# Kernel optimization log

Hardware: AMD Instinct MI355X
Metric: run time of the kernel (lower is better)

## Reference

```python
"""Hybrid interleaved decoder trunk: DEPTH layers with alternating token mixers.

Layer i (i even): forgetting attention (FoX). Layer i (i odd): dilated sliding-window
attention with three (window, dilation) head groups merged by softmax denominators.
Every layer is a Conformer-style macaron: half-step SwiGLU -> token mixer -> half-step
SwiGLU. Each sub-layer has pre-RMSNorm plus adaLN shift/scale/gate from the conditioning c.

Inputs:  x (BATCH, SEQ, D_MODEL) f32, c (BATCH, D_MODEL) f32, positions (BATCH, SEQ) int32,
         plus per-layer parameters.
Output:  (BATCH, SEQ, D_MODEL).
"""
import jax, jax.numpy as jnp
from jax import lax

D_MODEL = 1024
BATCH = 8
SEQ = 4096
DEPTH = 4

N_MIXERS = 2
HEAD_DIM = 64
FOX_HEADS = D_MODEL // HEAD_DIM
DIL_HEADS = D_MODEL // HEAD_DIM
DIL_CONFIGS = ((128, 1), (512, 4), (2048, 16))
N_DIL_GROUPS = len(DIL_CONFIGS)
ROPE_THETA = 500000.0
ROPE_DIM = HEAD_DIM // 4
D_FF = 2816
Q_BLOCK = 128
EPS = 1e-6
MACARON_WEIGHT = 0.5
N_SUBLAYERS = 3
N_FOX_LAYERS = (DEPTH + 1) // 2
N_DIL_LAYERS = DEPTH // 2
FOX_IN = 3 * FOX_HEADS * HEAD_DIM + FOX_HEADS
DIL_IN = N_DIL_GROUPS * 3 * DIL_HEADS * HEAD_DIM


def rms_norm(x, g):
    xf = x.astype(jnp.float32)
    y = xf * lax.rsqrt(jnp.mean(xf * xf, axis=-1, keepdims=True) + EPS)
    return (y * g.astype(jnp.float32)).astype(x.dtype)


def modulate(h, shift, scale):
    return h * (1.0 + scale[:, None, :]) + shift[:, None, :]


def swiglu(h, w_gate, w_up, w_down):
    return (jax.nn.silu(h @ w_gate) * (h @ w_up)) @ w_down


def rope_tables(positions):
    half = ROPE_DIM // 2
    inv_freq = ROPE_THETA ** (-(jnp.arange(half, dtype=jnp.float32) * 2.0 / ROPE_DIM))
    ang = positions.astype(jnp.float32)[..., None] * inv_freq
    return jnp.cos(ang)[:, :, None, :], jnp.sin(ang)[:, :, None, :]


def apply_rope(x, cos, sin):
    half = ROPE_DIM // 2
    xr = x[..., :ROPE_DIM].astype(jnp.float32)
    x1, x2 = xr[..., :half], xr[..., half:]
    rot = jnp.concatenate([x1 * cos - x2 * sin, x2 * cos + x1 * sin], axis=-1).astype(x.dtype)
    return jnp.concatenate([rot, x[..., ROPE_DIM:]], axis=-1)


def fox_attention(h, w_in, b_f, q_gain, k_gain, w_out):
    """Forgetting attention: causal softmax with logit[t,s] += sum_{s<j<=t} log f_j, QK-norm, no rotary."""
    B, S, _ = h.shape
    H, hd = FOX_HEADS, HEAD_DIM
    proj = h @ w_in
    qkv = proj[..., : 3 * H * hd].reshape(B, S, 3, H, hd)
    f_logit = proj[..., 3 * H * hd:].astype(jnp.float32) + b_f.astype(jnp.float32)
    q = rms_norm(qkv[:, :, 0], q_gain).transpose(0, 2, 1, 3)
    k = rms_norm(qkv[:, :, 1], k_gain).transpose(0, 2, 1, 3)
    v = qkv[:, :, 2].transpose(0, 2, 1, 3)
    cum = jnp.cumsum(jax.nn.log_sigmoid(f_logit), axis=1).transpose(0, 2, 1)
    scale = hd ** -0.5
    outs = []
    for blk in range(S // Q_BLOCK):
        q0 = blk * Q_BLOCK
        kv_len = q0 + Q_BLOCK
        logits = jnp.einsum("bhqd,bhkd->bhqk", q[:, :, q0:kv_len], k[:, :, :kv_len]).astype(jnp.float32) * scale
        logits = logits + cum[:, :, q0:kv_len, None] - cum[:, :, None, :kv_len]
        q_idx = q0 + jnp.arange(Q_BLOCK)
        k_idx = jnp.arange(kv_len)
        mask = k_idx[None, :] <= q_idx[:, None]
        logits = jnp.where(mask[None, None], logits, -jnp.inf)
        p = jax.nn.softmax(logits, axis=-1).astype(v.dtype)
        outs.append(jnp.einsum("bhqk,bhkd->bhqd", p, v[:, :, :kv_len]))
    o = jnp.concatenate(outs, axis=2).transpose(0, 2, 1, 3).reshape(B, S, H * hd)
    return o @ w_out


def dilated_group(q, k, v, window, dilation):
    """Causal dilated window: query t attends t, t-d, t-2d, ..., t-window (keys gathered by stride).
    Returns output (B,S,H,hd) and log softmax denominator (B,S,H)."""
    B, S, H, hd = q.shape
    n_keys = window // dilation + 1
    offsets = dilation * jnp.arange(n_keys)
    scale = hd ** -0.5

    def block_fn(q0):
        qb = lax.dynamic_slice_in_dim(q, q0, Q_BLOCK, axis=1)
        t = q0 + jnp.arange(Q_BLOCK)
        idx = t[:, None] - offsets[None, :]
        valid = idx >= 0
        idx_c = jnp.maximum(idx, 0)
        kb = jnp.take(k, idx_c, axis=1)
        vb = jnp.take(v, idx_c, axis=1)
        logits = jnp.einsum("bqhd,bqkhd->bhqk", qb, kb).astype(jnp.float32) * scale
        logits = jnp.where(valid[None, None], logits, -jnp.inf)
        lse = jax.nn.logsumexp(logits, axis=-1)
        p = jnp.exp(logits - lse[..., None]).astype(v.dtype)
        ob = jnp.einsum("bhqk,bqkhd->bqhd", p, vb)
        return ob, lse

    starts = jnp.arange(S // Q_BLOCK) * Q_BLOCK
    o, lse = lax.map(block_fn, starts)
    o = o.transpose(1, 0, 2, 3, 4).reshape(B, S, H, hd)
    lse = lse.transpose(1, 0, 3, 2).reshape(B, S, H)
    return o, lse


def dilated_attention(h, cos, sin, w_in, q_gain, k_gain, w_out):
    """LongNet-style mixture of dilations; groups merged per head slot by softmax denominators."""
    B, S, _ = h.shape
    H, hd = DIL_HEADS, HEAD_DIM
    proj = (h @ w_in).reshape(B, S, N_DIL_GROUPS, 3, H, hd)
    outs, lses = [], []
    for g, (window, dilation) in enumerate(DIL_CONFIGS):
        q = apply_rope(rms_norm(proj[:, :, g, 0], q_gain[g]), cos, sin)
        k = apply_rope(rms_norm(proj[:, :, g, 1], k_gain[g]), cos, sin)
        o, lse = dilated_group(q, k, proj[:, :, g, 2], window, dilation)
        outs.append(o)
        lses.append(lse)
    alpha = jax.nn.softmax(jnp.stack(lses, axis=0), axis=0)
    o = jnp.sum(alpha[..., None] * jnp.stack(outs, axis=0).astype(jnp.float32), axis=0).astype(h.dtype)
    return o.reshape(B, S, H * hd) @ w_out


def setup_inputs(seed: int = 0) -> dict:
    key = jax.random.key(seed)
    ks = jax.random.split(key, 20)
    D = D_MODEL
    nrm = jax.random.normal
    x = nrm(ks[0], (BATCH, SEQ, D), jnp.float32)
    c = nrm(ks[1], (BATCH, D), jnp.float32)
    offs = jax.random.randint(ks[2], (BATCH, 1), 0, 4096, dtype=jnp.int32)
    positions = (offs + jnp.arange(SEQ, dtype=jnp.int32)[None, :]).astype(jnp.int32)
    mod_w = nrm(ks[3], (DEPTH, D, N_SUBLAYERS * 3 * D), jnp.float32) * (0.5 * D ** -0.5)
    mod_b = nrm(ks[4], (DEPTH, N_SUBLAYERS * 3 * D), jnp.float32) * 0.01
    norm_g = 1.0 + 0.02 * nrm(ks[5], (DEPTH, N_SUBLAYERS, D), jnp.float32)
    ffn_w_gate = nrm(ks[6], (DEPTH, 2, D, D_FF), jnp.float32) * D ** -0.5
    ffn_w_up = nrm(ks[7], (DEPTH, 2, D, D_FF), jnp.float32) * D ** -0.5
    ffn_w_down = nrm(ks[8], (DEPTH, 2, D_FF, D), jnp.float32) * D_FF ** -0.5
    fox_w_in = nrm(ks[9], (N_FOX_LAYERS, D, FOX_IN), jnp.float32) * D ** -0.5
    fox_b_f = jax.random.uniform(ks[10], (N_FOX_LAYERS, FOX_HEADS), jnp.float32, 1.0, 6.0)
    fox_q_g = 1.0 + 0.02 * nrm(ks[11], (N_FOX_LAYERS, HEAD_DIM), jnp.float32)
    fox_k_g = 1.0 + 0.02 * nrm(ks[12], (N_FOX_LAYERS, HEAD_DIM), jnp.float32)
    fox_w_out = nrm(ks[13], (N_FOX_LAYERS, FOX_HEADS * HEAD_DIM, D), jnp.float32) * (FOX_HEADS * HEAD_DIM) ** -0.5
    dil_w_in = nrm(ks[14], (N_DIL_LAYERS, D, DIL_IN), jnp.float32) * D ** -0.5
    dil_q_g = 1.0 + 0.02 * nrm(ks[15], (N_DIL_LAYERS, N_DIL_GROUPS, HEAD_DIM), jnp.float32)
    dil_k_g = 1.0 + 0.02 * nrm(ks[16], (N_DIL_LAYERS, N_DIL_GROUPS, HEAD_DIM), jnp.float32)
    dil_w_out = nrm(ks[17], (N_DIL_LAYERS, DIL_HEADS * HEAD_DIM, D), jnp.float32) * (DIL_HEADS * HEAD_DIM) ** -0.5
    return {"x": x, "c": c, "positions": positions, "mod_w": mod_w, "mod_b": mod_b,
            "norm_g": norm_g, "ffn_w_gate": ffn_w_gate, "ffn_w_up": ffn_w_up,
            "ffn_w_down": ffn_w_down, "fox_w_in": fox_w_in, "fox_b_f": fox_b_f,
            "fox_q_g": fox_q_g, "fox_k_g": fox_k_g, "fox_w_out": fox_w_out,
            "dil_w_in": dil_w_in, "dil_q_g": dil_q_g, "dil_k_g": dil_k_g, "dil_w_out": dil_w_out}


def reference(x, c, positions, mod_w, mod_b, norm_g, ffn_w_gate, ffn_w_up, ffn_w_down,
              fox_w_in, fox_b_f, fox_q_g, fox_k_g, fox_w_out,
              dil_w_in, dil_q_g, dil_k_g, dil_w_out):
    B = x.shape[0]
    D = x.shape[-1]
    cos, sin = rope_tables(positions)
    c_act = jax.nn.silu(c)
    for i in range(DEPTH):
        mod = (c_act @ mod_w[i] + mod_b[i]).reshape(B, N_SUBLAYERS, 3, D)
        shift, scale, gate = mod[:, :, 0], mod[:, :, 1], mod[:, :, 2]
        h = modulate(rms_norm(x, norm_g[i, 0]), shift[:, 0], scale[:, 0])
        x = x + MACARON_WEIGHT * gate[:, 0, None, :] * swiglu(h, ffn_w_gate[i, 0], ffn_w_up[i, 0], ffn_w_down[i, 0])
        h = modulate(rms_norm(x, norm_g[i, 1]), shift[:, 1], scale[:, 1])
        j = i // N_MIXERS
        if i % N_MIXERS == 0:
            y = fox_attention(h, fox_w_in[j], fox_b_f[j], fox_q_g[j], fox_k_g[j], fox_w_out[j])
        else:
            y = dilated_attention(h, cos, sin, dil_w_in[j], dil_q_g[j], dil_k_g[j], dil_w_out[j])
        x = x + gate[:, 1, None, :] * y
        h = modulate(rms_norm(x, norm_g[i, 2]), shift[:, 2], scale[:, 2])
        x = x + MACARON_WEIGHT * gate[:, 2, None, :] * swiglu(h, ffn_w_gate[i, 1], ffn_w_up[i, 1], ffn_w_down[i, 1])
    return x
```

## Files before the change

kernel.hip:

```cpp
#include <hip/hip_runtime.h>
#include <hip/hip_cooperative_groups.h>
#include <hip/hip_bf16.h>
#include <cstdio>
#include <cstdint>
#include <cmath>
namespace cg = cooperative_groups;
namespace pg8 {
#define PG8_LAS __attribute__((address_space(3)))
typedef unsigned short bf16_t;
typedef short bf16x8 __attribute__((ext_vector_type(8)));
typedef float f32x4 __attribute__((ext_vector_type(4)));
typedef unsigned u32x4 __attribute__((ext_vector_type(4)));
constexpr int BM = 256, BK = 64, HALF = 128, HTB = HALF * BK * 2  , STAGE_BYTES = 8 * HTB, NXCD = 8, WGM = 8;

__host__ __device__ __forceinline__ int lds_byte(int r, int c) { const int st = (r >> 4) * 2 + (c >> 5), rr = r & 15, cc = c & 31, ob = rr * 64 + cc * 2; return st * 1024 + (ob ^ (((ob >> 9) & 1) << 5)); }
__host__ __device__ __forceinline__ void stage_rc(int b, int& R, int& C) { const int st = b / 1024, sb = b % 1024, swz = sb ^ (((sb >> 9) & 1) << 5); R = (st >> 1) * 16 + swz / 64; C = (st & 1) * 32 + (swz % 64) / 2; }
__host__ __device__ __forceinline__ int perm32(int rho) { const int n = rho >> 4, i = rho & 15; return 8 * (i >> 2) + 4 * n + (i & 3); }

struct Unit { int pm, pn; };
struct Gemm { const bf16_t* A; const bf16_t* Bt; int M, N, K; };

struct StaticOrder {
    int nM, nN, nwg, G, c;
    __host__ __device__ void init(int M, int N, int G_, int c_) { nM = M / BM; nN = N / BM; nwg = nM * nN; G = G_; c = c_; }
// ... 25 lines not shown
                float v[8];
#pragma unroll
                for (int n = 0; n < 2; ++n)
#pragma unroll
                    for (int e = 0; e < 4; ++e) {
                        const float g = acc[ai][0][m][n][e], up = acc[ai][1][m][n][e];
                        const float s = __builtin_amdgcn_rcpf(1.0f + __builtin_amdgcn_exp2f(-1.4426950408889634f * g));
                        v[n * 4 + e] = g * s * up;
                    }
                u32x4 w; w.x = cvt_pk_bf16(v[0], v[1]); w.y = cvt_pk_bf16(v[2], v[3]); w.z = cvt_pk_bf16(v[4], v[5]); w.w = cvt_pk_bf16(v[6], v[7]);
                *(u32x4*)rowp = w;
            }
    }
};

struct EpiResid {
    static constexpr bool PERM = true, AFTER_DRAIN = false;
    const float* xin; float* xout; const float* coef;
    __device__ __forceinline__ void operator()(const f32x4 (&acc)[2][2][4][2], const Unit& u, int wr, int wc, int fr, int fq) const {
        const int row0 = u.pm * BM + wr * 64 + fr, col0 = u.pn * BM + wc * 32 + 8 * fq;
        const float* cf = coef + (size_t)(u.pm >> 4) * P_MODN + col0;
        f32x4 cv[2][2];
#pragma unroll
        for (int bj = 0; bj < 2; ++bj)
#pragma unroll
            for (int n = 0; n < 2; ++n) cv[bj][n] = *(const f32x4*)(cf + bj * HALF + n * 4);
#pragma unroll
        for (int ai = 0; ai < 2; ++ai)
#pragma unroll
            for (int m = 0; m < 4; ++m) {
                const size_t off = (size_t)(row0 + ai * HALF + m * 16) * P_DM + col0;
#pragma unroll
                for (int bj = 0; bj < 2; ++bj)
#pragma unroll
                    for (int n = 0; n < 2; ++n) {
                        const f32x4 xi = *(const f32x4*)(xin + off + bj * HALF + n * 4);
                        *(f32x4*)(xout + off + bj * HALF + n * 4) = xi + cv[bj][n] * acc[ai][bj][m][n];
                    }
            }
    }
};

struct EpiQKV {
    static constexpr bool PERM = true, AFTER_DRAIN = false;
    bf16_t* out; int fox; const float* qg; const float* kg; const float* cs; const float* sn;
    __device__ __forceinline__ void operator()(const f32x4 (&acc)[2][2][4][2], const Unit& u, int wr, int wc, int fr, int fq) const {
        int which, colbase, pitch; bf16_t* base; const float* gq; const float* gk;
        if (fox) { which = u.pn >> 2; base = out + (size_t)which * ((size_t)P_MT * P_DM); pitch = P_DM; colbase = (u.pn & 3) * 256; gq = qg; gk = kg; }
        else { const int grp = u.pn / 12; which = (u.pn % 12) >> 2; base = out; pitch = 9216; colbase = u.pn * 256; gq = qg + grp * 64; gk = kg + grp * 64; }
        const int row0 = u.pm * BM + wr * 64 + fr;
        const int cw = colbase + wc * 64 + 8 * fq;
        if (which == 2) {
#pragma unroll
            for (int ai = 0; ai < 2; ++ai)
// ... 2 lines not shown
                    bf16_t* rowp = base + (size_t)(row0 + ai * HALF + m * 16) * pitch + cw;
#pragma unroll
                    for (int bj = 0; bj < 2; ++bj) {
                        const f32x4 v0 = acc[ai][bj][m][0], v1 = acc[ai][bj][m][1];
                        u32x4 w; w.x = cvt_pk_bf16(v0[0], v0[1]); w.y = cvt_pk_bf16(v0[2], v0[3]); w.z = cvt_pk_bf16(v1[0], v1[1]); w.w = cvt_pk_bf16(v1[2], v1[3]);
                        *(u32x4*)(rowp + bj * 32) = w;
                    }
                }
        } else {
            const float* gp = (which == 0) ? gq : gk; const float osc = (which == 0) ? P_C2 : 1.0f;
            f32x4 gv[2][2];
#pragma unroll
            for (int bj = 0; bj < 2; ++bj)
#pragma unroll
                for (int n = 0; n < 2; ++n) gv[bj][n] = *(const f32x4*)(gp + 32 * bj + 8 * fq + 4 * n) * osc;
#pragma unroll
            for (int ai = 0; ai < 2; ++ai)
#pragma unroll
                for (int m = 0; m < 4; ++m) {
                    const int row = row0 + ai * HALF + m * 16;
                    f32x4 v[2][2]; float ss = 0.f;
#pragma unroll
                    for (int bj = 0; bj < 2; ++bj)
#pragma unroll
                        for (int n = 0; n < 2; ++n) { v[bj][n] = acc[ai][bj][m][n]; const f32x4 t = v[bj][n] * v[bj][n]; ss += (t[0] + t[1]) + (t[2] + t[3]); }
                    ss += __shfl_xor(ss, 16); ss += __shfl_xor(ss, 32);
                    const float rstd = 1.0f / sqrtf(ss * (1.0f / 64.0f) + 1e-6f);
#pragma unroll
                    for (int bj = 0; bj < 2; ++bj)
#pragma unroll
                        for (int n = 0; n < 2; ++n) v[bj][n] = v[bj][n] * rstd * gv[bj][n];
                    if (!fox) {
#pragma unroll
                        for (int n = 0; n < 2; ++n) {
                            const f32x4 c = *(const f32x4*)(cs + (size_t)row * 8 + 4 * n), s = *(const f32x4*)(sn + (size_t)row * 8 + 4 * n);
                            f32x4 oth;
#pragma unroll
                            for (int e = 0; e < 4; ++e) oth[e] = __shfl_xor(v[0][n][e], 16);
                            const f32x4 r0 = v[0][n] * c - oth * s, r1 = v[0][n] * c + oth * s;
                            v[0][n] = (fq == 0) ? r0 : ((fq == 1) ? r1 : v[0][n]);
                        }
                    }
                    bf16_t* rowp = base + (size_t)row * pitch + cw;
#pragma unroll
                    for (int bj = 0; bj < 2; ++bj) {
                        const f32x4 v0 = v[bj][0], v1 = v[bj][1];
                        u32x4 w; w.x = cvt_pk_bf16(v0[0], v0[1]); w.y = cvt_pk_bf16(v0[2], v0[3]); w.z = cvt_pk_bf16(v1[0], v1[1]); w.w = cvt_pk_bf16(v1[2], v1[3]);
                        *(u32x4*)(rowp + bj * 32) = w;
                    }
                }
        }
    }
};

// ... 159 lines not shown
    bf16x8 qr[4];
#pragma unroll
    for (int d0 = 0; d0 < 4; ++d0) qr[d0] = *(const bf16x8*)(U.Q + (long)uq * U.stride + d0 * 16 + hi * 8);
    float m = -1e30f, l = 0.f;
    f32x16 o0, o1;
#pragma unroll
    for (int r = 0; r < 16; ++r) { o0[r] = 0.f; o1[r] = 0.f; }
    LAS float* wsf = (LAS float*)(lds + WSF_OFF) + wid * 64;
    const LAS float* cumL = (const LAS float*)(lds + CUM_OFF);
    const int wq_lo = U.q0 + wid * 32, wq_hi = wq_lo + 31;
    u32x4 kreg, vreg;
    {
        const long go = (long)U.t_lo * 64 * U.stride;
        kreg = *(const u32x4*)(kg + go); vreg = *(const u32x4*)(vg + go);
        *(LAS u32x4*)(lds + kst) = kreg; *(LAS u32x4*)(lds + vst) = vreg;
    }
    const LAS unsigned char* vp0 = lds + VOFF + ((lane >> 4) & 1) * 32 + (lane & 3) * 8 + (4 * hi + ((lane & 15) >> 2)) * 64;
    const LAS unsigned char* kp0 = lds + KOFF + hi * 1024 + r32 * 16;
    for (int t = U.t_lo; t < U.t_hi; ++t) {
        const int cur = (t - U.t_lo) & 1;
        const bool more = (t + 1 < U.t_hi);
        if (more) { const long go = (long)(t + 1) * 64 * U.stride; kreg = *(const u32x4*)(kg + go); vreg = *(const u32x4*)(vg + go); }
        __syncthreads();
        const bool need = (64 * t <= wq_hi) && (64 * t + 63 >= wq_lo - U.window);
        if (need) {
            const LAS unsigned char* kb = kp0 + cur * 8192;
            f32x16 p0, p1;
#pragma unroll
            for (int r = 0; r < 16; ++r) { p0[r] = 0.f; p1[r] = 0.f; }
#pragma unroll
            for (int d0 = 0; d0 < 4; ++d0) {
                const bf16x8 b0 = *(const LAS bf16x8*)(kb + d0 * 2048), b1 = *(const LAS bf16x8*)(kb + d0 * 2048 + 512);
                p0 = __builtin_amdgcn_mfma_f32_32x32x16_bf16(b0, qr[d0], p0, 0, 0, 0);
                p1 = __builtin_amdgcn_mfma_f32_32x32x16_bf16(b1, qr[d0], p1, 0, 0, 0);
            }
            if (U.bias) {
#pragma unroll
                for (int g = 0; g < 4; ++g) {
// ... 35 lines not shown
            for (int c = 0; c < 4; ++c) {
                pw[0][c] = cvtpk(p0[2 * c], p0[2 * c + 1]); pw[1][c] = cvtpk(p0[8 + 2 * c], p0[8 + 2 * c + 1]);
                pw[2][c] = cvtpk(p1[2 * c], p1[2 * c + 1]); pw[3][c] = cvtpk(p1[8 + 2 * c], p1[8 + 2 * c + 1]);
            }
            const LAS unsigned char* vp = vp0 + cur * 8192;
#pragma unroll
            for (int ks = 0; ks < 4; ++ks) {
                const s16x4 a0 = vtr(vp + ks * 1024), a1 = vtr(vp + ks * 1024 + 512), c0 = vtr(vp + 4096 + ks * 1024), c1 = vtr(vp + 4096 + ks * 1024 + 512);
                const bf16x8 pa = __builtin_bit_cast(bf16x8, pw[ks]);
                const bf16x8 v0 = (bf16x8){a0[0], a0[1], a0[2], a0[3], a1[0], a1[1], a1[2], a1[3]};
                const bf16x8 v1 = (bf16x8){c0[0], c0[1], c0[2], c0[3], c1[0], c1[1], c1[2], c1[3]};
                o0 = __builtin_amdgcn_mfma_f32_32x32x16_bf16(pa, v0, o0, 0, 0, 0);
                o1 = __builtin_amdgcn_mfma_f32_32x32x16_bf16(pa, v1, o1, 0, 0, 0);
            }
        }
        if (more) { *(LAS u32x4*)(lds + kst + (cur ^ 1) * 8192) = kreg; *(LAS u32x4*)(lds + vst + (cur ^ 1) * 8192) = vreg; }
    }
    l += __shfl_xor(l, 32);
    if (hi == 0) { wsf[32 + r32] = l; if (U.lse && !U.dry) U.lse[(long)uq * U.lse_stride] = m + __builtin_amdgcn_logf(l); }
    if (U.dry) return;
    bf16_t* Ow = U.O + (long)(U.q0 + wid * 32) * U.stride;
#pragma unroll
    for (int g = 0; g < 4; ++g) {
        const f32x4 lv = *(const LAS f32x4*)(wsf + 32 + 8 * g + 4 * hi);
#pragma unroll
        for (int e = 0; e < 4; ++e) {
            const int r = 4 * g + e; const float rl = 1.0f / lv[e];
            bf16_t* op = Ow + (long)crow(r, hi) * U.stride + r32;
            const unsigned w0 = cvtpk(o0[r] * rl, 0.f), w1 = cvtpk(o1[r] * rl, 0.f);
            op[0] = (bf16_t)(w0 & 0xffffu); op[32] = (bf16_t)(w1 & 0xffffu);
        }
// ... 68 lines not shown
      asm volatile("ds_read_b64_tr_b16 %0,%1 offset:%c2":"=&v"(lo[ks]):"v"(vb),"i"(d0*4096+ks*1024):"memory");
      asm volatile("ds_read_b64_tr_b16 %0,%1 offset:%c2":"=&v"(hi[ks]):"v"(vb),"i"(d0*4096+ks*1024+512):"memory");}
    asm volatile("s_waitcnt lgkmcnt(0)":::"memory");SBAR();
    #define PK(k) (bf16x8){lo[k][0],lo[k][1],lo[k][2],lo[k][3],hi[k][0],hi[k][1],hi[k][2],hi[k][3]}
    o[d0]=__builtin_amdgcn_mfma_f32_32x32x16_bf16(pa0,PK(0),o[d0],0,0,0);
    o[d0]=__builtin_amdgcn_mfma_f32_32x32x16_bf16(pa1,PK(1),o[d0],0,0,0);
    o[d0]=__builtin_amdgcn_mfma_f32_32x32x16_bf16(pa2,PK(2),o[d0],0,0,0);
    o[d0]=__builtin_amdgcn_mfma_f32_32x32x16_bf16(pa3,PK(3),o[d0],0,0,0);
    #undef PK
  }
}

#ifndef ATTN_STORE16
#define ATTN_STORE16(p,v) (*(u32x4*)(p)=(v))
#endif
template<int THRL> __device__ __forceinline__ void attn_unit(int b,int h,int qb,const bf16*Q,const bf16*__restrict__ K,const bf16*__restrict__ V,bf16*O,char*shm){
  int tid_=threadIdx.x; asm volatile("":"+v"(tid_)); const int tid=tid_,lane=tid&63,r32=lane&31,hi=lane>>5; const int wid=__builtin_amdgcn_readfirstlane(tid>>6);
  const long rowbase=(long)b*SEQ; const int q0=qb*QB;
  const bf16*Qw=Q+(rowbase+q0+wid*QBLK)*DM+h*D;
  const bf16*Kh=K+rowbase*DM+h*D,*Vh=V+rowbase*DM+h*D;
  const unsigned lds0=(unsigned)(uintptr_t)shm;
  float*wsf=(float*)(shm+LDS_WS)+wid*64;
  const bf16*ksrc=Kh+(long)lane*DM+wid*8;
  const bf16*vsrc=Vh+(long)(16*(wid&3)+(lane>>2))*DM+(wid>>2)*32+(lane&3)*8;
  const unsigned kdst=lds0+LDS_K+wid*1024, vdst=lds0+LDS_V+wid*1024;
  #define DMA_K(t,slot) glds16(ksrc+(long)(t)*KVBLK*DM,(unsigned)__builtin_amdgcn_readfirstlane(kdst+(slot)))
  #define DMA_V(t,slot) glds16(vsrc+(long)(t)*KVBLK*DM,(unsigned)__builtin_amdgcn_readfirstlane(vdst+(slot)))
  const int vb0=(int)(lds0+LDS_V)+((lane>>4)&1)*32+(lane&3)*8+(4*hi+((lane&15)>>2))*64;
  const char*Kbase=shm+LDS_K; bf16x8 kf[8];
  typedef __attribute__((address_space(3))) const float* lds_fptr; typedef __attribute__((address_space(3))) const f32x4v* lds_f4ptr;
  const lds_cptr shm3=(lds_cptr)shm; const lds_fptr dLh=(lds_fptr)(shm3+D_OFF)+4*hi; const lds_fptr ctL=(lds_fptr)(shm3+CT_OFF); const lds_cptr kp0=shm3+LDS_K+hi*1024+r32*16; const lds_cptr vp0=shm3+LDS_V+((lane>>4)&1)*32+(lane&3)*8+(4*hi+((lane&15)>>2))*64;
// ... 98 lines not shown
  #undef STEP
  #undef ENDW
  {auto rr=__builtin_amdgcn_permlane32_swap(__float_as_uint(l_reg),__float_as_uint(l_reg),false,false);l_reg=__uint_as_float(rr[0])+__uint_as_float(rr[1]);}
  if(hi==0)wsf[32+r32]=l_reg;asm volatile("s_waitcnt lgkmcnt(0)":::"memory");
  float rli[16];
  #pragma unroll
  for(int r=0;r<16;++r)rli[r]=__builtin_amdgcn_rcpf(wsf[32+crow(r,hi)]);
  bf16*Ow=O+(rowbase+q0+wid*QBLK)*DM+h*D;
  { bf16*stg=(bf16*)(shm+LDS_OST)+wid*2048;
    #pragma unroll
    for(int r=0;r<16;++r){const int orow=crow(r,hi);
      #pragma unroll
      for(int d0=0;d0<2;++d0)stg[orow*64+d0*32+r32]=__float2bfloat16(o[d0][r]*rli[r]);}
    asm volatile("s_waitcnt lgkmcnt(0)":::"memory");
    #pragma unroll
    for(int i=0;i<4;++i){const int row=i*8+(lane>>3),ch=lane&7; const u32x4 v=*(const u32x4*)(stg+row*64+ch*8); ATTN_STORE16(Ow+(long)row*DM+ch*8,v);} }
  asm volatile("s_waitcnt lgkmcnt(0)\n\ts_barrier":::"memory");
  #undef DMA_K
  #undef DLD
  #undef DMA_V
  #undef CMASK
  #undef START
  #undef RESC
  #undef ROT
}
constexpr int ATTN_LDS_BYTES=LDS_BYTES;
struct AttnTensors { const bf16* Q; const bf16* K; const bf16* V; bf16* O; };
struct AttnUnit { int bh; int qb; };
struct StaticOrder {
  int vcu;
  __device__ __forceinline__ explicit StaticOrder(int grid,int block):vcu((block%8)*(grid/8)+block/8){}
// ... 15 lines not shown
typedef unsigned u32x2 __attribute__((ext_vector_type(2)));

constexpr int NB = 8, SEQ = 4096, DM = 1024, MT = NB * SEQ, FF = 2816, NH = 16, MODN = 9216;
constexpr int NTHREADS = 512, NWAVES = 8;
constexpr float LOG2E = 1.4426950408889634f;
constexpr size_t MiB = (size_t)1 << 20;
constexpr size_t WS_BAR = 0, WS_BAR_BYTES = 16384;
constexpr size_t WS_MOD = 1 * MiB, WS_COS = 3 * MiB, WS_SIN = 4 * MiB, WS_CUM = 5 * MiB, WS_CHT = 7 * MiB, WS_LSE = 8 * MiB;
constexpr size_t WS_W = 16 * MiB, FFN_BLK = (size_t)(2 * FF * DM + DM * FF) * 2, FFN_DOWN_OFF = (size_t)2 * FF * DM * 2;
constexpr size_t WS_FOXIN = WS_W + 8 * FFN_BLK, FOXIN_SZ = (size_t)3072 * DM * 2;
constexpr size_t WS_FOXOUT = WS_FOXIN + 2 * FOXIN_SZ, OUT_SZ = (size_t)DM * DM * 2;
constexpr size_t WS_DILIN = WS_FOXOUT + 2 * OUT_SZ, DILIN_SZ = (size_t)9216 * DM * 2;
constexpr size_t WS_DILOUT = WS_DILIN + 2 * DILIN_SZ;
constexpr size_t WS_H = WS_DILOUT + 2 * OUT_SZ;
constexpr size_t WS_BIG = WS_H + (size_t)MT * DM * 2;
constexpr size_t WS_END = WS_BIG + (size_t)(MT / 2) * 9216 * 2;
static_assert(WS_W + 8 * FFN_BLK == 148 * MiB && WS_H == 204 * MiB && WS_END == 556 * MiB, "workspace map");
constexpr int LDS_BYTES = 147456;

__device__ __forceinline__ unsigned f2bf(float f) { unsigned u = __builtin_bit_cast(unsigned, f); return (u + 0x7fffu + ((u >> 16) & 1u)) >> 16; }
__device__ __forceinline__ unsigned pk2(float lo, float hi) { return f2bf(lo) | (f2bf(hi) << 16); }
__device__ __forceinline__ float bflo(unsigned w) { return __builtin_bit_cast(float, w << 16); }
__device__ __forceinline__ float bfhi(unsigned w) { return __builtin_bit_cast(float, w & 0xffff0000u); }
__device__ __forceinline__ float wave_sum(float v) {
#pragma unroll
    for (int o = 1; o < 64; o <<= 1) v += __shfl_xor(v, o);
    return v;
}

__device__ __forceinline__ int fresh_tid() { int t = threadIdx.x; asm volatile("" : "+v"(t)); return t; }
struct Args { const void* in[18]; float* out; unsigned char* ws; int ph_lo, ph_hi; };

// ... 90 lines not shown
                continue;
            }
            r -= 8 * 3 * I_FFN;
            if (r < 2 * I_FIN) { const int j = r / I_FIN; r -= j * I_FIN; conv_item(fin + (size_t)j * DM * 3088, DM, 3088, 96, (bf16_t*)(ws + WS_FOXIN + (size_t)j * FOXIN_SZ), 3, scr, r, lane); continue; }
            r -= 2 * I_FIN;
            if (r < 2 * I_OUT) { const int j = r / I_OUT; r -= j * I_OUT; conv_item(fout + (size_t)j * DM * DM, DM, DM, 32, (bf16_t*)(ws + WS_FOXOUT + (size_t)j * OUT_SZ), 0, scr, r, lane); continue; }
            r -= 2 * I_OUT;
            if (r < 2 * I_DIN) { const int j = r / I_DIN; r -= j * I_DIN; conv_item(din + (size_t)j * DM * 9216, DM, 9216, 288, (bf16_t*)(ws + WS_DILIN + (size_t)j * DILIN_SZ), 3, scr, r, lane); continue; }
            r -= 2 * I_DIN;
            { const int j = r / I_OUT; r -= j * I_OUT; conv_item(dout + (size_t)j * DM * DM, DM, DM, 32, (bf16_t*)(ws + WS_DILOUT + (size_t)j * OUT_SZ), 0, scr, r, lane); }
        }
    }
}

template <bool FOX>
__device__ __forceinline__ void norm_phase(LAS unsigned char* lds, const float* xin, const float* g, const float* sc1p, const float* shift, bf16_t* hout,
                                           const float* wf_src, const float* bfv, float* cumloc, float* chtot) {
    const int tid = fresh_tid(), lane = tid & 63, wid = __builtin_amdgcn_readfirstlane(tid >> 6);
    const int G = gridDim.x;
    LAS float* wfL = (LAS float*)lds;
    if (FOX) {
        for (int k = tid; k < DM; k += NTHREADS) {
            const float* src = wf_src + (size_t)k * 3088;
#pragma unroll
            for (int q = 0; q < 4; ++q) { const f32x4 v = *(const f32x4*)(src + 4 * q);
#pragma unroll
                for (int e = 0; e < 4; ++e) wfL[(4 * q + e) * DM + k] = v[e]; }
        }
        __syncthreads();
    }
    for (int chunk = blockIdx.x; chunk < MT / 128; chunk += G) {
        const int b = chunk >> 5;
        const int row_base = chunk * 128 + wid * 16;
        f32x4 A[4], Bc[4];
#pragma unroll
        for (int j = 0; j < 4; ++j) {
            const int col = 4 * lane + 256 * j;
            A[j] = *(const f32x4*)(g + col) * *(const f32x4*)(sc1p + (size_t)b * MODN + col);
            Bc[j] = *(const f32x4*)(shift + (size_t)b * MODN + col);
        }
        float run = 0.f;
#pragma unroll 1
        for (int rg = 0; rg < 4; ++rg) {
            f32x4 hv[4][4];
#pragma unroll
            for (int rr = 0; rr < 4; ++rr) {
                const float* xr = xin + (size_t)(row_base + rg * 4 + rr) * DM + 4 * lane;
#pragma unroll
                for (int j = 0; j < 4; ++j) hv[rr][j] = *(const f32x4*)(xr + 256 * j);
            }
#pragma unroll
            for (int rr = 0; rr < 4; ++rr) {
                float ss = 0.f;
#pragma unroll
                for (int j = 0; j < 4; ++j) { const f32x4 t = hv[rr][j] * hv[rr][j]; ss += (t[0] + t[1]) + (t[2] + t[3]); }
                ss = wave_sum(ss);
                const float rstd = 1.0f / sqrtf(ss * (1.0f / DM) + 1e-6f);
                bf16_t* orow = hout + (size_t)(row_base + rg * 4 + rr) * DM + 4 * lane;
#pragma unroll
                for (int j = 0; j < 4; ++j) {
                    hv[rr][j] = hv[rr][j] * rstd * A[j] + Bc[j];
                    u32x2 w; w.x = pk2(hv[rr][j][0], hv[rr][j][1]); w.y = pk2(hv[rr][j][2], hv[rr][j][3]);
                    *(u32x2*)(orow + 256 * j) = w;
                }
// ... 55 lines not shown
        u32x4 o0, o1;
#pragma unroll
        for (int e = 0; e < 4; ++e) { o0[e] = pk2(acc[2 * e], acc[2 * e + 1]); o1[e] = pk2(acc[8 + 2 * e], acc[8 + 2 * e + 1]); }
        u32x4* op = (u32x4*)(hout + (size_t)row * DM + 16 * lane);
        op[0] = o0; op[1] = o1;
    }
}

__device__ __forceinline__ void fox_attn_phase(int dry, LAS unsigned char* lds, bf16_t* Qb, const bf16_t* Kb, const bf16_t* Vb, const float* cumloc, const float* chtot) {
    const int tid = fresh_tid(), lane = tid & 63;
    const int G = gridDim.x;
    LAS float* dL = (LAS float*)(lds + fatt::D_OFF);
    LAS float* ctL = (LAS float*)(lds + fatt::CT_OFF);
    LAS float* pfL = (LAS float*)(lds + fatt::PFX_OFF);
    LAS float* wtL = (LAS float*)(lds + fatt::WT_OFF);
    for (int i = 0;; ++i) {
        const int id = i * G + blockIdx.x; if (id >= NB * NH * 16) break;
        const int bh = id & 127, jj = id >> 7, qb = jj ^ ((jj >> 1) & 1);
        __syncthreads();
        {
            float v = (tid < 256) ? chtot[bh * 256 + tid] : 0.f; const float own = v;
#pragma unroll
            for (int off = 1; off < 64; off <<= 1) { const float t = __shfl_up(v, off); if (lane >= off) v += t; }
            if (lane == 63 && tid < 256) wtL[tid >> 6] = v;
            __syncthreads();
            float pre = 0.f;
            for (int w = 0; w < (tid >> 6); ++w) pre += (w < 4) ? wtL[w] : 0.f;
            if (tid < 256) pfL[tid] = v - own + pre;
        }
        __syncthreads();
        const int nk = qb * 256 + 256;
        for (int s = tid; s < nk; s += NTHREADS) {
            const int se = s | 63;
            const float a = -(cumloc[(size_t)bh * SEQ + s] + pfL[s >> 4]) * LOG2E;
            const float c = -(cumloc[(size_t)bh * SEQ + se] + pfL[se >> 4]) * LOG2E;
            dL[s] = a - c;
            if (s == se) ctL[s >> 6] = c;
        }
        if (tid == 0) ctL[nk >> 6] = 0.f;
        __syncthreads();
        fatt::attn_unit<8>(bh >> 4, bh & 15, qb, (const fatt::bf16*)Qb, (const fatt::bf16*)Kb, (const fatt::bf16*)Vb, (fatt::bf16*)Qb, (char*)(unsigned char*)lds);
    }
}
__device__ __forceinline__ void dil_attn_phase(int dry, LAS unsigned char* lds, bf16_t* qkv, float* lse) {
    const int G = gridDim.x;
    for (int i = 0;; ++i) {
        const int id = i * G + blockIdx.x; if (id >= 4 * NH * 48) break;
        const int sub = id & 15, g = (id >> 4) % 3, h = (id / 48) & 15, bl = id / 768;
        int d, rho, blk;
        if (g == 0) { d = 1; rho = 0; blk = sub; } else if (g == 1) { d = 4; rho = sub >> 2; blk = sub & 3; } else { d = 16; rho = sub; blk = 0; }
        __syncthreads();
        att::Unit U;
        const size_t rowl = (size_t)bl * SEQ + rho;
        bf16_t* qp = qkv + rowl * 9216 + (size_t)g * 3072 + h * 64;
        U.Q = qp; U.K = qp + 1024; U.V = qp + 2048; U.O = qp; U.stride = (long)d * 9216;
        U.q0 = blk * 256; U.t_lo = (4 * blk - 2 > 0) ? 4 * blk - 2 : 0; U.t_hi = 4 * blk + 4; U.window = 128; U.bias = 0; U.dry = dry;
// ... 82 lines not shown
    CArgs& a = fresh_args();
    if (ph == 0) { if (PMASK & 1) prologue_phase(a, lds); return; }
    int p = ph - 1, layer = 0, n;
    for (;;) { n = (layer & 1) ? 14 : 10; if (p < n) break; p -= n; ++layer; }
    const bool dil = (layer & 1) != 0; const int j = layer >> 1;
    int op, sub, hb = 0, ffn = 0;
    if (p < 3) { sub = 0; ffn = 0; op = p; }
    else if (p >= n - 3) { sub = 2; ffn = 1; op = p - (n - 3); }
    else { sub = 1; const int q = p - 3;
        if (!dil) op = (q == 0) ? OP_NORM : (q == 1) ? OP_QKV : (q == 2) ? OP_ATT : OP_OUT;
        else if (q == 0) op = OP_NORM; else if (q == 7) op = OP_OUT; else { hb = (q - 1) / 3; const int r = (q - 1) % 3; op = (r == 0) ? OP_PROJ : (r == 1) ? OP_DATT : OP_MERGE; } }
    unsigned char* ws = a.ws;
    const float* x0 = (const float*)a.in[0];
    float* xo = a.out;
    const bool first = (layer == 0 && sub == 0);
    const float* xin = first ? x0 : (const float*)xo;
    const float* modl = (const float*)(ws + WS_MOD) + (size_t)layer * NB * MODN + (size_t)sub * 3 * DM;
    bf16_t* HB = (bf16_t*)(ws + WS_H);
    bf16_t* BIG = (bf16_t*)(ws + WS_BIG);
    const int G = gridDim.x, bid = blockIdx.x;
    const int f = layer * 2 + ffn;
    if (op == OP_NORM && (PMASK & 2)) {
        const float* g = (const float*)a.in[5] + (size_t)(layer * 3 + sub) * DM;
        if (sub == 1 && !dil)
            norm_phase<true>(lds, xin, g, modl + DM, modl, HB, (const float*)a.in[9] + (size_t)j * DM * 3088 + 3072, (const float*)a.in[10] + j * NH, (float*)(ws + WS_CUM), (float*)(ws + WS_CHT));
        else
            norm_phase<false>(lds, xin, g, modl + DM, modl, HB, nullptr, nullptr, nullptr, nullptr);
    } else if ((op == OP_GU || op == OP_DOWN || op == OP_OUT || op == OP_QKV || op == OP_PROJ) && (PMASK & 4)) {
        pg8::Gemm gm; pg8::StaticOrder S; pg8::EpiAny E;
        E.kind = 0; E.s.Hd = BIG; E.r.xin = xin; E.r.xout = xo; E.r.coef = modl + 2 * DM;
        E.q.out = BIG; E.q.fox = 1; E.q.qg = nullptr; E.q.kg = nullptr; E.q.cs = nullptr; E.q.sn = nullptr;
        if (op == OP_GU) { gm = pg8::Gemm{HB, (const bf16_t*)(ws + WS_W + (size_t)f * FFN_BLK), MT, 2 * FF, DM}; E.kind = 0; }
        else if (op == OP_DOWN) { gm = pg8::Gemm{BIG, (const bf16_t*)(ws + WS_W + (size_t)f * FFN_BLK + FFN_DOWN_OFF), MT, DM, FF}; E.kind = 1; }
        else if (op == OP_OUT) { E.kind = 1;
            if (!dil) gm = pg8::Gemm{BIG, (const bf16_t*)(ws + WS_FOXOUT + (size_t)j * OUT_SZ), MT, DM, DM};
            else gm = pg8::Gemm{HB, (const bf16_t*)(ws + WS_DILOUT + (size_t)j * OUT_SZ), MT, DM, DM}; }
        else if (op == OP_QKV) { E.kind = 2;
            gm = pg8::Gemm{HB, (const bf16_t*)(ws + WS_FOXIN + (size_t)j * FOXIN_SZ), MT, 3072, DM};
            E.q.qg = (const float*)a.in[11] + j * 64; E.q.kg = (const float*)a.in[12] + j * 64; }
        else { E.kind = 2; E.q.fox = 0;
            gm = pg8::Gemm{HB + (size_t)hb * (MT / 2) * DM, (const bf16_t*)(ws + WS_DILIN + (size_t)j * DILIN_SZ), MT / 2, 9216, DM};
            E.q.qg = (const float*)a.in[15] + j * 192; E.q.kg = (const float*)a.in[16] + j * 192;
            E.q.cs = (const float*)(ws + WS_COS) + (size_t)hb * (MT / 2) * 8; E.q.sn = (const float*)(ws + WS_SIN) + (size_t)hb * (MT / 2) * 8; }
        if (dry) E.kind = 3;
        S.init(gm.M, gm.N, G, bid);
// ... 79 lines not shown
```

Before: 8.935 ms.

## Store residual stream in fp16 workspace, prefetch rope tables, deepen KV prefetch

```diff
diff --git a/kernel.hip b/kernel.hip
--- a/kernel.hip
+++ b/kernel.hip
@@ -63,9 +63,13 @@
     }
 };
 
+typedef _Float16 h16x2 __attribute__((ext_vector_type(2)));
+__device__ __forceinline__ unsigned pk_f16(float lo, float hi) { h16x2 v; v[0] = (_Float16)lo; v[1] = (_Float16)hi; return __builtin_bit_cast(unsigned, v); }
+__device__ __forceinline__ float f16lo(unsigned w) { return (float)__builtin_bit_cast(h16x2, w)[0]; }
+__device__ __forceinline__ float f16hi(unsigned w) { return (float)__builtin_bit_cast(h16x2, w)[1]; }
 struct EpiResid {
     static constexpr bool PERM = true, AFTER_DRAIN = false;
-    const float* xin; float* xout; const float* coef;
+    const void* xin; void* xout; const float* coef; int in_bf16, out_bf16;
     __device__ __forceinline__ void operator()(const f32x4 (&acc)[2][2][4][2], const Unit& u, int wr, int wc, int fr, int fq) const {
         const int row0 = u.pm * BM + wr * 64 + fr, col0 = u.pn * BM + wc * 32 + 8 * fq;
         const float* cf = coef + (size_t)(u.pm >> 4) * P_MODN + col0;
@@ -74,19 +78,50 @@
         for (int bj = 0; bj < 2; ++bj)
 #pragma unroll
             for (int n = 0; n < 2; ++n) cv[bj][n] = *(const f32x4*)(cf + bj * HALF + n * 4);
-#pragma unroll
-        for (int ai = 0; ai < 2; ++ai)
-#pragma unroll
-            for (int m = 0; m < 4; ++m) {
-                const size_t off = (size_t)(row0 + ai * HALF + m * 16) * P_DM + col0;
-#pragma unroll
-                for (int bj = 0; bj < 2; ++bj)
-#pragma unroll
-                    for (int n = 0; n < 2; ++n) {
-                        const f32x4 xi = *(const f32x4*)(xin + off + bj * HALF + n * 4);
-                        *(f32x4*)(xout + off + bj * HALF + n * 4) = xi + cv[bj][n] * acc[ai][bj][m][n];
+        if (in_bf16) {
+#pragma unroll
+            for (int ai = 0; ai < 2; ++ai) {
+                u32x4 raw[4][2];
+#pragma unroll
+                for (int m = 0; m < 4; ++m) {
+                    const size_t off = (size_t)(row0 + ai * HALF + m * 16) * P_DM + col0;
+#pragma unroll
+                    for (int bj = 0; bj < 2; ++bj) raw[m][bj] = *(const u32x4*)((const bf16_t*)xin + off + bj * HALF);
+                }
+                asm volatile("" ::: "memory");
+#pragma unroll
+                for (int m = 0; m < 4; ++m) {
+                    const size_t off = (size_t)(row0 + ai * HALF + m * 16) * P_DM + col0;
+#pragma unroll
+                    for (int bj = 0; bj < 2; ++bj) {
+                        const u32x4 w = raw[m][bj];
+                        const f32x4 x0 = (f32x4){f16lo(w.x), f16hi(w.x), f16lo(w.y), f16hi(w.y)};
+                        const f32x4 x1 = (f32x4){f16lo(w.z), f16hi(w.z), f16lo(w.w), f16hi(w.w)};
+                        const f32x4 v0 = x0 + cv[bj][0] * acc[ai][bj][m][0], v1 = x1 + cv[bj][1] * acc[ai][bj][m][1];
+                        if (out_bf16) {
+                            u32x4 o; o.x = pk_f16(v0[0], v0[1]); o.y = pk_f16(v0[2], v0[3]); o.z = pk_f16(v1[0], v1[1]); o.w = pk_f16(v1[2], v1[3]);
+                            *(u32x4*)((bf16_t*)xout + off + bj * HALF) = o;
+                        } else {
+                            *(f32x4*)((float*)xout + off + bj * HALF) = v0; *(f32x4*)((float*)xout + off + bj * HALF + 4) = v1;
+                        }
                     }
-            }
+                }
+            }
+        } else {
+#pragma unroll
+            for (int ai = 0; ai < 2; ++ai)
+#pragma unroll
+                for (int m = 0; m < 4; ++m) {
+                    const size_t off = (size_t)(row0 + ai * HALF + m * 16) * P_DM + col0;
+#pragma unroll
+                    for (int bj = 0; bj < 2; ++bj) {
+                        const f32x4 x0 = *(const f32x4*)((const float*)xin + off + bj * HALF), x1 = *(const f32x4*)((const float*)xin + off + bj * HALF + 4);
+                        const f32x4 v0 = x0 + cv[bj][0] * acc[ai][bj][m][0], v1 = x1 + cv[bj][1] * acc[ai][bj][m][1];
+                        u32x4 o; o.x = pk_f16(v0[0], v0[1]); o.y = pk_f16(v0[2], v0[3]); o.z = pk_f16(v1[0], v1[1]); o.w = pk_f16(v1[2], v1[3]);
+                        *(u32x4*)((bf16_t*)xout + off + bj * HALF) = o;
+                    }
+                }
+        }
     }
 };
 
@@ -119,6 +154,11 @@
             for (int bj = 0; bj < 2; ++bj)
 #pragma unroll
                 for (int n = 0; n < 2; ++n) gv[bj][n] = *(const f32x4*)(gp + 32 * bj + 8 * fq + 4 * n) * osc;
+            f32x4 rc[2], rs[2];
+            if (!fox) {
+#pragma unroll
+                for (int n = 0; n < 2; ++n) { rc[n] = *(const f32x4*)(cs + (size_t)row0 * 8 + 4 * n); rs[n] = *(const f32x4*)(sn + (size_t)row0 * 8 + 4 * n); }
+            }
 #pragma unroll
             for (int ai = 0; ai < 2; ++ai)
 #pragma unroll
@@ -136,13 +176,21 @@
 #pragma unroll
                         for (int n = 0; n < 2; ++n) v[bj][n] = v[bj][n] * rstd * gv[bj][n];
                     if (!fox) {
+                        f32x4 c[2], s[2];
+#pragma unroll
+                        for (int n = 0; n < 2; ++n) { c[n] = rc[n]; s[n] = rs[n]; }
+                        if (!(ai == 1 && m == 3)) {
+                            const int nrow = row0 + ((ai * 4 + m + 1) >> 2) * HALF + ((m + 1) & 3) * 16;
+#pragma unroll
+                            for (int n = 0; n < 2; ++n) { rc[n] = *(const f32x4*)(cs + (size_t)nrow * 8 + 4 * n); rs[n] = *(const f32x4*)(sn + (size_t)nrow * 8 + 4 * n); }
+                            asm volatile("" ::: "memory");
+                        }
 #pragma unroll
                         for (int n = 0; n < 2; ++n) {
-                            const f32x4 c = *(const f32x4*)(cs + (size_t)row * 8 + 4 * n), s = *(const f32x4*)(sn + (size_t)row * 8 + 4 * n);
                             f32x4 oth;
 #pragma unroll
                             for (int e = 0; e < 4; ++e) oth[e] = __shfl_xor(v[0][n][e], 16);
-                            const f32x4 r0 = v[0][n] * c - oth * s, r1 = v[0][n] * c + oth * s;
+                            const f32x4 r0 = v[0][n] * c[n] - oth * s[n], r1 = v[0][n] * c[n] + oth * s[n];
                             v[0][n] = (fq == 0) ? r0 : ((fq == 1) ? r1 : v[0][n]);
                         }
                     }
@@ -332,14 +380,15 @@
         const long go = (long)U.t_lo * 64 * U.stride;
         kreg = *(const u32x4*)(kg + go); vreg = *(const u32x4*)(vg + go);
         *(LAS u32x4*)(lds + kst) = kreg; *(LAS u32x4*)(lds + vst) = vreg;
+        if (U.t_lo + 1 < U.t_hi) { const long g1 = go + 64 * U.stride; kreg = *(const u32x4*)(kg + g1); vreg = *(const u32x4*)(vg + g1); }
     }
     const LAS unsigned char* vp0 = lds + VOFF + ((lane >> 4) & 1) * 32 + (lane & 3) * 8 + (4 * hi + ((lane & 15) >> 2)) * 64;
     const LAS unsigned char* kp0 = lds + KOFF + hi * 1024 + r32 * 16;
     for (int t = U.t_lo; t < U.t_hi; ++t) {
         const int cur = (t - U.t_lo) & 1;
-        const bool more = (t + 1 < U.t_hi);
-        if (more) { const long go = (long)(t + 1) * 64 * U.stride; kreg = *(const u32x4*)(kg + go); vreg = *(const u32x4*)(vg + go); }
         __syncthreads();
+        if (t + 1 < U.t_hi) { *(LAS u32x4*)(lds + kst + (cur ^ 1) * 8192) = kreg; *(LAS u32x4*)(lds + vst + (cur ^ 1) * 8192) = vreg; }
+        if (t + 2 < U.t_hi) { const long go = (long)(t + 2) * 64 * U.stride; kreg = *(const u32x4*)(kg + go); vreg = *(const u32x4*)(vg + go); }
         const bool need = (64 * t <= wq_hi) && (64 * t + 63 >= wq_lo - U.window);
         if (need) {
             const LAS unsigned char* kb = kp0 + cur * 8192;
@@ -405,7 +454,6 @@
                 o1 = __builtin_amdgcn_mfma_f32_32x32x16_bf16(pa, v1, o1, 0, 0, 0);
             }
         }
-        if (more) { *(LAS u32x4*)(lds + kst + (cur ^ 1) * 8192) = kreg; *(LAS u32x4*)(lds + vst + (cur ^ 1) * 8192) = vreg; }
     }
     l += __shfl_xor(l, 32);
     if (hi == 0) { wsf[32 + r32] = l; if (U.lse && !U.dry) U.lse[(long)uq * U.lse_stride] = m + __builtin_amdgcn_logf(l); }
@@ -504,7 +552,7 @@
 #ifndef ATTN_STORE16
 #define ATTN_STORE16(p,v) (*(u32x4*)(p)=(v))
 #endif
-template<int THRL> __device__ __forceinline__ void attn_unit(int b,int h,int qb,const bf16*Q,const bf16*__restrict__ K,const bf16*__restrict__ V,bf16*O,char*shm){
+template<int THRL> __device__ __forceinline__ void attn_unit(int b,int h,int qb,const bf16*Q,const bf16*__restrict__ K,const bf16*__restrict__ V,bf16*O,char*shm,int dry=0){
   int tid_=threadIdx.x; asm volatile("":"+v"(tid_)); const int tid=tid_,lane=tid&63,r32=lane&31,hi=lane>>5; const int wid=__builtin_amdgcn_readfirstlane(tid>>6);
   const long rowbase=(long)b*SEQ; const int q0=qb*QB;
   const bf16*Qw=Q+(rowbase+q0+wid*QBLK)*DM+h*D;
@@ -633,7 +681,7 @@
       for(int d0=0;d0<2;++d0)stg[orow*64+d0*32+r32]=__float2bfloat16(o[d0][r]*rli[r]);}
     asm volatile("s_waitcnt lgkmcnt(0)":::"memory");
     #pragma unroll
-    for(int i=0;i<4;++i){const int row=i*8+(lane>>3),ch=lane&7; const u32x4 v=*(const u32x4*)(stg+row*64+ch*8); ATTN_STORE16(Ow+(long)row*DM+ch*8,v);} }
+    for(int i=0;i<4;++i){const int row=i*8+(lane>>3),ch=lane&7; const u32x4 v=*(const u32x4*)(stg+row*64+ch*8); if(!dry)ATTN_STORE16(Ow+(long)row*DM+ch*8,v);} }
   asm volatile("s_waitcnt lgkmcnt(0)\n\ts_barrier":::"memory");
   #undef DMA_K
   #undef DLD
@@ -679,8 +727,9 @@
 constexpr size_t WS_DILOUT = WS_DILIN + 2 * DILIN_SZ;
 constexpr size_t WS_H = WS_DILOUT + 2 * OUT_SZ;
 constexpr size_t WS_BIG = WS_H + (size_t)MT * DM * 2;
-constexpr size_t WS_END = WS_BIG + (size_t)(MT / 2) * 9216 * 2;
-static_assert(WS_W + 8 * FFN_BLK == 148 * MiB && WS_H == 204 * MiB && WS_END == 556 * MiB, "workspace map");
+constexpr size_t WS_XB = WS_BIG + (size_t)(MT / 2) * 9216 * 2;
+constexpr size_t WS_END = WS_XB + (size_t)MT * DM * 2;
+static_assert(WS_W + 8 * FFN_BLK == 148 * MiB && WS_H == 204 * MiB && WS_END == 620 * MiB, "workspace map");
 constexpr int LDS_BYTES = 147456;
 
 __device__ __forceinline__ unsigned f2bf(float f) { unsigned u = __builtin_bit_cast(unsigned, f); return (u + 0x7fffu + ((u >> 16) & 1u)) >> 16; }
@@ -801,7 +850,7 @@
 }
 
 template <bool FOX>
-__device__ __forceinline__ void norm_phase(LAS unsigned char* lds, const float* xin, const float* g, const float* sc1p, const float* shift, bf16_t* hout,
+__device__ __forceinline__ void norm_phase(LAS unsigned char* lds, const void* xin, int x_bf16, const float* g, const float* sc1p, const float* shift, bf16_t* hout,
                                            const float* wf_src, const float* bfv, float* cumloc, float* chtot) {
     const int tid = fresh_tid(), lane = tid & 63, wid = __builtin_amdgcn_readfirstlane(tid >> 6);
     const int G = gridDim.x;
@@ -832,9 +881,14 @@
             f32x4 hv[4][4];
 #pragma unroll
             for (int rr = 0; rr < 4; ++rr) {
-                const float* xr = xin + (size_t)(row_base + rg * 4 + rr) * DM + 4 * lane;
-#pragma unroll
-                for (int j = 0; j < 4; ++j) hv[rr][j] = *(const f32x4*)(xr + 256 * j);
+                const size_t xo = (size_t)(row_base + rg * 4 + rr) * DM + 4 * lane;
+                if (x_bf16) {
+#pragma unroll
+                    for (int j = 0; j < 4; ++j) { const u32x2 w = *(const u32x2*)((const bf16_t*)xin + xo + 256 * j); hv[rr][j] = (f32x4){pg8::f16lo(w.x), pg8::f16hi(w.x), pg8::f16lo(w.y), pg8::f16hi(w.y)}; }
+                } else {
+#pragma unroll
+                    for (int j = 0; j < 4; ++j) hv[rr][j] = *(const f32x4*)((const float*)xin + xo + 256 * j);
+                }
             }
 #pragma unroll
             for (int rr = 0; rr < 4; ++rr) {
@@ -920,9 +974,11 @@
     LAS float* ctL = (LAS float*)(lds + fatt::CT_OFF);
     LAS float* pfL = (LAS float*)(lds + fatt::PFX_OFF);
     LAS float* wtL = (LAS float*)(lds + fatt::WT_OFF);
+    const int vcu = (blockIdx.x & 7) * 32 + (blockIdx.x >> 3);
     for (int i = 0;; ++i) {
-        const int id = i * G + blockIdx.x; if (id >= NB * NH * 16) break;
-        const int bh = id & 127, jj = id >> 7, qb = jj ^ ((jj >> 1) & 1);
+        int bh, qb;
+        if (G == 256) { if (i >= 8) break; bh = (vcu >> 3) * 4 + (i >> 1); qb = (i & 1) ? (vcu & 7) : 15 - (vcu & 7); }
+        else { const int id = i * G + blockIdx.x; if (id >= NB * NH * 16) break; const int jj = id >> 7; bh = id & 127; qb = jj ^ ((jj >> 1) & 1); }
         __syncthreads();
         {
             float v = (tid < 256) ? chtot[bh * 256 + tid] : 0.f; const float own = v;
@@ -945,7 +1001,7 @@
         }
         if (tid == 0) ctL[nk >> 6] = 0.f;
         __syncthreads();
-        fatt::attn_unit<8>(bh >> 4, bh & 15, qb, (const fatt::bf16*)Qb, (const fatt::bf16*)Kb, (const fatt::bf16*)Vb, (fatt::bf16*)Qb, (char*)(unsigned char*)lds);
+        fatt::attn_unit<40>(bh >> 4, bh & 15, qb, (const fatt::bf16*)Qb, (const fatt::bf16*)Kb, (const fatt::bf16*)Vb, (fatt::bf16*)Qb, (char*)(unsigned char*)lds, dry);
     }
 }
 __device__ __forceinline__ void dil_attn_phase(int dry, LAS unsigned char* lds, bf16_t* qkv, float* lse) {
@@ -1058,7 +1114,9 @@
     const float* x0 = (const float*)a.in[0];
     float* xo = a.out;
     const bool first = (layer == 0 && sub == 0);
-    const float* xin = first ? x0 : (const float*)xo;
+    bf16_t* XB = (bf16_t*)(ws + WS_XB);
+    const void* xin = first ? (const void*)x0 : (const void*)XB;
+    const bool last = (layer == 3 && sub == 2);
     const float* modl = (const float*)(ws + WS_MOD) + (size_t)layer * NB * MODN + (size_t)sub * 3 * DM;
     bf16_t* HB = (bf16_t*)(ws + WS_H);
     bf16_t* BIG = (bf16_t*)(ws + WS_BIG);
@@ -1067,12 +1125,12 @@
     if (op == OP_NORM && (PMASK & 2)) {
         const float* g = (const float*)a.in[5] + (size_t)(layer * 3 + sub) * DM;
         if (sub == 1 && !dil)
-            norm_phase<true>(lds, xin, g, modl + DM, modl, HB, (const float*)a.in[9] + (size_t)j * DM * 3088 + 3072, (const float*)a.in[10] + j * NH, (float*)(ws + WS_CUM), (float*)(ws + WS_CHT));
+            norm_phase<true>(lds, xin, first ? 0 : 1, g, modl + DM, modl, HB, (const float*)a.in[9] + (size_t)j * DM * 3088 + 3072, (const float*)a.in[10] + j * NH, (float*)(ws + WS_CUM), (float*)(ws + WS_CHT));
         else
-            norm_phase<false>(lds, xin, g, modl + DM, modl, HB, nullptr, nullptr, nullptr, nullptr);
+            norm_phase<false>(lds, xin, first ? 0 : 1, g, modl + DM, modl, HB, nullptr, nullptr, nullptr, nullptr);
     } else if ((op == OP_GU || op == OP_DOWN || op == OP_OUT || op == OP_QKV || op == OP_PROJ) && (PMASK & 4)) {
         pg8::Gemm gm; pg8::StaticOrder S; pg8::EpiAny E;
-        E.kind = 0; E.s.Hd = BIG; E.r.xin = xin; E.r.xout = xo; E.r.coef = modl + 2 * DM;
+        E.kind = 0; E.s.Hd = BIG; E.r.xin = xin; E.r.xout = last ? (void*)xo : (void*)XB; E.r.coef = modl + 2 * DM; E.r.in_bf16 = first ? 0 : 1; E.r.out_bf16 = last ? 0 : 1;
         E.q.out = BIG; E.q.fox = 1; E.q.qg = nullptr; E.q.kg = nullptr; E.q.cs = nullptr; E.q.sn = nullptr;
         if (op == OP_GU) { gm = pg8::Gemm{HB, (const bf16_t*)(ws + WS_W + (size_t)f * FFN_BLK), MT, 2 * FF, DM}; E.kind = 0; }
         else if (op == OP_DOWN) { gm = pg8::Gemm{BIG, (const bf16_t*)(ws + WS_W + (size_t)f * FFN_BLK + FFN_DOWN_OFF), MT, DM, FF}; E.kind = 1; }
```

Result: faster. 8.549 ms (-4.3%).
